# Optimization experiments

Measured on AMD Instinct MI355X. Metric: run time of the kernel, lower is better.

## Reference

```python
import math
import jax, jax.numpy as jnp
from jax import lax
import numpy as np

D_MODEL = 1024
BATCH = 16
SEQ = 256
DEPTH = 2
DEC_BATCH = 2
DEC_SEQ = 1024
PAST_LEN = 512

GRID_W = 64
HEAD_DIM = 64
MIX_A = D_MODEL // 2
MIX_B = D_MODEL // 4
MIX_C = D_MODEL - MIX_A - MIX_B
N_HEADS_A = MIX_A // (2 * HEAD_DIM)
KEY_DIM_B = HEAD_DIM
VAL_DIM_B = HEAD_DIM
N_HEADS_B = MIX_B // VAL_DIM_B
N_HEADS_C = MIX_C // HEAD_DIM
N_KV_C = N_HEADS_C // 2
GQA_GROUP = N_HEADS_C // N_KV_C
D_FF = 4 * D_MODEL
Q_BLOCK = 128
CHUNK = 64
ROPE_THETA = 10000.0
ROPE_AXIS_PAIRS = HEAD_DIM // 4
ALPHA = (2 * DEPTH) ** 0.25
BETA = (8 * DEPTH) ** -0.25
LN_EPS = 1e-6
RMS_EPS = 1e-6
F_MIN = 1e-6
PROJ_SIZES = (MIX_A, MIX_A, MIX_A,
              N_HEADS_B * KEY_DIM_B, N_HEADS_B * KEY_DIM_B,
              N_HEADS_B * KEY_DIM_B,
              N_HEADS_B * VAL_DIM_B, N_HEADS_B * VAL_DIM_B,
              MIX_C, N_KV_C * HEAD_DIM, N_KV_C * HEAD_DIM)
N_IN = sum(PROJ_SIZES)


def _layernorm(x, g, b):
    xf = x.astype(jnp.float32)
    mu = jnp.mean(xf, axis=-1, keepdims=True)
    var = jnp.mean(jnp.square(xf - mu), axis=-1, keepdims=True)
    return ((xf - mu) * lax.rsqrt(var + LN_EPS)).astype(x.dtype) * g + b


def _rmsnorm(x, g):
    xf = x.astype(jnp.float32)
    y = xf * lax.rsqrt(jnp.mean(jnp.square(xf), axis=-1, keepdims=True) + RMS_EPS)
    return y.astype(x.dtype) * g


def _axial_rope_tables(n_tokens):
    rows = n_tokens // GRID_W
    row = jnp.repeat(jnp.arange(rows, dtype=jnp.float32), GRID_W)
    col = (jnp.arange(rows * GRID_W) % GRID_W).astype(jnp.float32)
    inv = ROPE_THETA ** (-jnp.arange(ROPE_AXIS_PAIRS, dtype=jnp.float32) / ROPE_AXIS_PAIRS)
    ang = jnp.concatenate([row[:, None] * inv, col[:, None] * inv], axis=-1)
    return jnp.cos(ang), jnp.sin(ang)


def _apply_rope(x, cos, sin):
    shp = x.shape
    bshape = (1, cos.shape[0]) + (1,) * (x.ndim - 3) + (cos.shape[1],)
    c, s = cos.reshape(bshape), sin.reshape(bshape)
    xf = x.astype(jnp.float32).reshape(shp[:-1] + (HEAD_DIM // 2, 2))
    x1, x2 = xf[..., 0], xf[..., 1]
    out = jnp.stack([x1 * c - x2 * s, x1 * s + x2 * c], axis=-1)
    return out.reshape(shp).astype(x.dtype)


def _query_block_sweep(fn, q):
    B, T = q.shape[:2]
    nb = T // Q_BLOCK
    qb = jnp.moveaxis(q.reshape((B, nb, Q_BLOCK) + q.shape[2:]), 1, 0)
    out = jnp.moveaxis(lax.map(fn, qb), 0, 1)
    return out.reshape((B, T) + out.shape[3:])


def _diff_attn_block(qb, k, v, lam):
    s = jnp.einsum('bqhmd,bkhmd->bhmqk', qb, k).astype(jnp.float32) * HEAD_DIM ** -0.5
    p = jax.nn.softmax(s, axis=-1)
    w = p[:, :, 0] - lam * p[:, :, 1]
    return jnp.einsum('bhqk,bkhe->bqhe', w.astype(v.dtype), v)


def _gqa_block(qb, k, v):
    s = jnp.einsum('bqngd,bknd->bngqk', qb, k).astype(jnp.float32) * HEAD_DIM ** -0.5
    p = jax.nn.softmax(s, axis=-1).astype(v.dtype)
    return jnp.einsum('bngqk,bknd->bqngd', p, v)


def _log_forget(x, lb):
    lb = lb.astype(jnp.float32)
    f = lb + (1.0 - lb) * jax.nn.sigmoid(x.astype(jnp.float32))
    return jnp.log(jnp.maximum(f, F_MIN))


def _hgrn2_scan(q, k, v, g, s0):
    B, T, H, DK = q.shape
    DV = v.shape[-1]
    nc = T // CHUNK

    def chunks(a):
        a = a.astype(jnp.float32).reshape((B, nc, CHUNK) + a.shape[2:])
        return jnp.moveaxis(a, 1, 0)

    causal = jnp.tril(jnp.ones((CHUNK, CHUNK), dtype=bool))[None, :, :, None, None]

    def step(S, xs):
        qc, kc, vc, gc = xs
        b = jnp.cumsum(gc, axis=1)
        o_inter = jnp.einsum('bthk,bhkv->bthv', qc * jnp.exp(b), S)
        diff = b[:, :, None] - b[:, None, :]
        decay = jnp.where(causal, jnp.exp(jnp.where(causal, diff, 0.0)), 0.0)
        attn = jnp.einsum('bthk,bshk,btshk->bths', qc, kc, decay)
        o_intra = jnp.einsum('bths,bshv->bthv', attn, vc)
        b_end = b[:, -1]
        S = jnp.exp(b_end)[..., None] * S + jnp.einsum(
            'bshk,bshv->bhkv', kc * jnp.exp(b_end[:, None] - b), vc)
        return S, o_inter + o_intra

    s_fin, o = lax.scan(step, s0.astype(jnp.float32), (chunks(q), chunks(k), chunks(v), chunks(g)))
    return jnp.moveaxis(o, 0, 1).reshape(B, T, H, DV), s_fin


def _token_mixer(h, lp, li, rope, ctx):
    B, T, _ = h.shape
    z = h @ lp['w_in']
    qa, ka, va, qb, fb_f, fb_b, ib, gb, qc, kc, vc = jnp.split(
        z, np.cumsum(PROJ_SIZES)[:-1].tolist(), axis=-1)
    qa = qa.reshape(B, T, N_HEADS_A, 2, HEAD_DIM)
    ka = ka.reshape(B, T, N_HEADS_A, 2, HEAD_DIM)
    va = va.reshape(B, T, N_HEADS_A, 2 * HEAD_DIM)
    qc = _rmsnorm(qc.reshape(B, T, N_HEADS_C, HEAD_DIM), lp['qnorm_g'])
    kc = _rmsnorm(kc.reshape(B, T, N_KV_C, HEAD_DIM), lp['knorm_g'])
    vc = vc.reshape(B, T, N_KV_C, HEAD_DIM)
    if ctx is None:
        ka_all, va_all, kc_all, vc_all = ka, va, kc, vc
        s0_f = s0_b = jnp.zeros((B, N_HEADS_B, KEY_DIM_B, VAL_DIM_B), jnp.float32)
    else:
        cos, sin = rope
        qa = _apply_rope(qa, cos, sin)
        qc = _apply_rope(qc, cos, sin)
        ka_all = jnp.concatenate([_apply_rope(ka, cos, sin), ctx[0]], axis=1)
        va_all = jnp.concatenate([va, ctx[1]], axis=1)
        kc_all = jnp.concatenate([_apply_rope(kc, cos, sin), ctx[2]], axis=1)
        vc_all = jnp.concatenate([vc, ctx[3]], axis=1)
        s0_f, s0_b = ctx[4], ctx[5]

    lam_init = 0.8 - 0.6 * math.exp(-0.3 * li)
    lam = (jnp.exp(jnp.sum(lp['lam_q1'].astype(jnp.float32) * lp['lam_k1'].astype(jnp.float32)))
           - jnp.exp(jnp.sum(lp['lam_q2'].astype(jnp.float32) * lp['lam_k2'].astype(jnp.float32)))
           + lam_init)
    oa = _query_block_sweep(lambda q: _diff_attn_block(q, ka_all, va_all, lam), qa)
    oa = _rmsnorm(oa, lp['subln_g']) * (1.0 - lam_init)

    g_f = _log_forget(fb_f, lp['lb_fwd']).reshape(B, T, N_HEADS_B, KEY_DIM_B)
    g_b = _log_forget(fb_b, lp['lb_bwd']).reshape(B, T, N_HEADS_B, KEY_DIM_B)
    qb = jax.nn.silu(qb).reshape(B, T, N_HEADS_B, KEY_DIM_B)
    vb = ib.reshape(B, T, N_HEADS_B, VAL_DIM_B)
    flip = lambda a: jnp.flip(a, axis=1)
    o_f, s_f = _hgrn2_scan(qb, -jnp.expm1(g_f), vb, g_f, s0_f)
    o_b, s_b = _hgrn2_scan(flip(qb), -jnp.expm1(flip(g_b)), flip(vb), flip(g_b), s0_b)
    ob = (o_f + flip(o_b)).astype(h.dtype)
    ob = _rmsnorm(ob, lp['gnorm_g']) * jax.nn.silu(gb.reshape(B, T, N_HEADS_B, VAL_DIM_B))

    oc = _query_block_sweep(lambda q: _gqa_block(q, kc_all, vc_all),
                            qc.reshape(B, T, N_KV_C, GQA_GROUP, HEAD_DIM))

    mixed = jnp.concatenate([oa.reshape(B, T, MIX_A), ob.reshape(B, T, MIX_B),
                             oc.reshape(B, T, MIX_C)], axis=-1)
    own = (ka, va, kc, vc, s_f.astype(h.dtype), s_b.astype(h.dtype))
    return mixed @ lp['w_out'], own


def _layer(x, mod, lp, li, rope, ctx):
    sh1, sc1, g1, sh2, sc2, g2 = jnp.split(mod, 6, axis=-1)
    m, own = _token_mixer(x * (1.0 + sc1) + sh1, lp, li, rope, ctx)
    x = _layernorm(ALPHA * x + g1 * m, lp['ln1_g'], lp['ln1_b'])
    hid = jnp.square(jax.nn.relu((x * (1.0 + sc2) + sh2) @ lp['w_ff1']))
    x = _layernorm(ALPHA * x + g2 * (hid @ lp['w_ff2']), lp['ln2_g'], lp['ln2_b'])
    return x, own


def setup_inputs(seed: int = 0) -> dict:
    key = jax.random.key(seed)
    ks = jax.random.split(key, 32)
    f32 = jnp.float32
    nrm = lambda k, shape, s=1.0: s * jax.random.normal(k, shape, f32)
    return {
        'x_prompt': nrm(ks[0], (BATCH, SEQ, D_MODEL)),
        'x_sample': nrm(ks[1], (DEC_BATCH, DEC_SEQ, D_MODEL)),
        'cache_a_k': nrm(ks[2], (DEC_BATCH, DEPTH, PAST_LEN, N_HEADS_A, 2, HEAD_DIM)),
        'cache_a_v': nrm(ks[3], (DEC_BATCH, DEPTH, PAST_LEN, N_HEADS_A, 2 * HEAD_DIM)),
        'cache_c_k': nrm(ks[4], (DEC_BATCH, DEPTH, PAST_LEN, N_KV_C, HEAD_DIM)),
        'cache_c_v': nrm(ks[5], (DEC_BATCH, DEPTH, PAST_LEN, N_KV_C, HEAD_DIM)),
        'state_b_fwd': nrm(ks[6], (DEC_BATCH, DEPTH, N_HEADS_B, KEY_DIM_B, VAL_DIM_B)),
        'state_b_bwd': nrm(ks[7], (DEC_BATCH, DEPTH, N_HEADS_B, KEY_DIM_B, VAL_DIM_B)),
        'c': nrm(ks[8], (DEC_BATCH, D_MODEL)),
        'c_ctx': nrm(ks[9], (D_MODEL,)),
        'w_ada': nrm(ks[10], (DEPTH, D_MODEL, 6 * D_MODEL), 0.5 * D_MODEL ** -0.5),
        'b_ada': nrm(ks[11], (DEPTH, 6 * D_MODEL), 0.02),
        'w_in': nrm(ks[12], (DEPTH, D_MODEL, N_IN), D_MODEL ** -0.5),
        'w_out': nrm(ks[13], (DEPTH, MIX_A + MIX_B + MIX_C, D_MODEL), BETA * (MIX_A + MIX_B + MIX_C) ** -0.5),
        'lam_q1': nrm(ks[14], (DEPTH, HEAD_DIM), 0.1),
        'lam_k1': nrm(ks[15], (DEPTH, HEAD_DIM), 0.1),
        'lam_q2': nrm(ks[16], (DEPTH, HEAD_DIM), 0.1),
        'lam_k2': nrm(ks[17], (DEPTH, HEAD_DIM), 0.1),
        'subln_g': 1.0 + nrm(ks[18], (DEPTH, 2 * HEAD_DIM), 0.02),
        'lb_logits_fwd': nrm(ks[19], (DEPTH, N_HEADS_B * KEY_DIM_B), 0.5),
        'lb_logits_bwd': nrm(ks[20], (DEPTH, N_HEADS_B * KEY_DIM_B), 0.5),
        'gnorm_g': 1.0 + nrm(ks[21], (DEPTH, VAL_DIM_B), 0.02),
        'qnorm_g': 1.0 + nrm(ks[22], (DEPTH, HEAD_DIM), 0.02),
        'knorm_g': 1.0 + nrm(ks[23], (DEPTH, HEAD_DIM), 0.02),
        'ln1_g': 1.0 + nrm(ks[24], (DEPTH, D_MODEL), 0.02),
        'ln1_b': nrm(ks[25], (DEPTH, D_MODEL), 0.02),
        'ln2_g': 1.0 + nrm(ks[26], (DEPTH, D_MODEL), 0.02),
        'ln2_b': nrm(ks[27], (DEPTH, D_MODEL), 0.02),
        'w_ff1': nrm(ks[28], (DEPTH, D_MODEL, D_FF), D_MODEL ** -0.5),
        'w_ff2': nrm(ks[29], (DEPTH, D_FF, D_MODEL), BETA * D_FF ** -0.5),
    }


def reference(x_prompt, x_sample, cache_a_k, cache_a_v, cache_c_k, cache_c_v, state_b_fwd,
              state_b_bwd, c, c_ctx, w_ada, b_ada, w_in, w_out, lam_q1, lam_k1, lam_q2, lam_k2,
              subln_g, lb_logits_fwd, lb_logits_bwd, gnorm_g, qnorm_g, knorm_g, ln1_g, ln1_b,
              ln2_g, ln2_b, w_ff1, w_ff2):
    sm_f = jax.nn.softmax(lb_logits_fwd.astype(jnp.float32), axis=0)
    sm_b = jax.nn.softmax(lb_logits_bwd.astype(jnp.float32), axis=0)
# ... rest of the reference not shown
```

## Files before the change

kernel.hip:

```cpp
#include <hip/hip_runtime.h>
#include <hip/hip_cooperative_groups.h>
#include <stdint.h>
#include <stdio.h>
namespace cg = cooperative_groups;

#ifndef MULTI_LAUNCH
#define MULTI_LAUNCH 0
#endif

#define DI __device__ __forceinline__
typedef unsigned short u16;
using bf16x8 = __attribute__((ext_vector_type(8))) short;
using f32x4 = __attribute__((ext_vector_type(4))) float;
typedef __bf16 bf2_t __attribute__((ext_vector_type(2)));
typedef float f2_t __attribute__((ext_vector_type(2)));
typedef unsigned u32x4 __attribute__((ext_vector_type(4)));
typedef unsigned u32x2 __attribute__((ext_vector_type(2)));

constexpr int D = 1024, NTOK = 6144, NCTX = 4096, NIN = 3328, DFF = 4096;
constexpr float ALPHA = 1.41421356237309515f;
constexpr float LOG2E = 1.44269504088896341f;
constexpr int LDS_BYTES = 75776;
constexpr int NPHASE = 18;

// ... 17 lines not shown
constexpr size_t O_DEC = O_KV + (size_t)768 * 4096 * 4;
constexpr size_t O_MIXED = O_DEC + (size_t)768 * 64 * 4;
constexpr size_t O_XPRE1 = O_MIXED + (size_t)NTOK * 1024 * 2;
constexpr size_t O_ST1 = O_XPRE1 + (size_t)NTOK * 1024 * 4;
constexpr size_t O_XPRE2 = O_ST1 + (size_t)NTOK * 32 * 4;
constexpr size_t O_ST2 = O_XPRE2 + (size_t)NTOK * 1024 * 4;
constexpr size_t O_ABF = O_ST2 + (size_t)NTOK * 32 * 4;
constexpr size_t O_HQ = O_ABF + (size_t)NTOK * 1024 * 2;
constexpr size_t O_HGF = O_HQ + (size_t)NTOK * 256 * 4;
constexpr size_t O_HGB = O_HGF + (size_t)NTOK * 256 * 4;
constexpr size_t O_HI = O_HGB + (size_t)NTOK * 256 * 4;
constexpr size_t O_HSG = O_HI + (size_t)NTOK * 256 * 4;
constexpr size_t O_OI = O_HSG + (size_t)NTOK * 256 * 4;
constexpr size_t O_QE = O_OI + (size_t)2 * NTOK * 256 * 4;
constexpr size_t O_END1 = O_QE + (size_t)2 * NTOK * 256 * 4;
constexpr size_t O_HID = O_HQ;
constexpr size_t O_END2 = O_HID + (size_t)NTOK * 4096 * 2;
static_assert(O_END2 <= O_END1, "HID alias must fit");
static_assert(O_END1 <= (size_t)256 * 1024 * 1024, "workspace too big");

constexpr size_t OUT_YP = 0, OUT_YS = 4194304, OUT_AK = 6291456, OUT_AV = 10485760, OUT_CK = 14680064,
                 OUT_CV = 15728640, OUT_SF = 16777216, OUT_SB = 17301504;

struct P {
  const float* in[30];
  float* out;
  char* ws;
};

DI unsigned pack2(float a, float b) {
  f2_t v = {a, b};
  bf2_t r = __builtin_convertvector(v, bf2_t);
  return __builtin_bit_cast(unsigned, r);
}
DI u16 f2bf(float x) { return (u16)(pack2(x, 0.f) & 0xffffu); }
DI float ex2(float x) { return __builtin_amdgcn_exp2f(x); }
DI float siluf(float x) { return x / (1.f + expf(-x)); }
DI float shx(float v, int m) { return __shfl_xor(v, m, 64); }
DI float red16(float x) {
  x += __builtin_bit_cast(float, __builtin_amdgcn_update_dpp(0, __builtin_bit_cast(int, x), 0xB1, 0xF, 0xF, true));
  x += __builtin_bit_cast(float, __builtin_amdgcn_update_dpp(0, __builtin_bit_cast(int, x), 0x4E, 0xF, 0xF, true));
  x += __builtin_bit_cast(float, __builtin_amdgcn_update_dpp(0, __builtin_bit_cast(int, x), 0x141, 0xF, 0xF, true));
  x += __builtin_bit_cast(float, __builtin_amdgcn_update_dpp(0, __builtin_bit_cast(int, x), 0x140, 0xF, 0xF, true));
  return x;
}
DI float xor1(float x) { return __builtin_bit_cast(float, __builtin_amdgcn_update_dpp(0, __builtin_bit_cast(int, x), 0xB1, 0xF, 0xF, true)); }
DI int ltid() { int t = threadIdx.x; asm volatile("" : "+v"(t)); return t; }
#define MFMA16(a, b, c) __builtin_amdgcn_mfma_f32_16x16x32_bf16((a), (b), (c), 0, 0, 0)

DI void p0_mod(const P& p, int item, char* smem) {
  float* ssilu = (float*)smem;
  float* red = ssilu + 3072;
  const int tid = ltid();
  __syncthreads();
  for (int i = tid; i < 3072; i += 256) {
    int w = i >> 10, k = i & 1023;
    float v = (w == 0) ? p.in[9][k] : p.in[8][(w - 1) * 1024 + k];
    ssilu[i] = siluf(v);
  }
  __syncthreads();
  const int li = item / 96, j0 = (item % 96) * 64;
  const int c4 = tid & 15, kp = tid >> 4;
  const float* W = p.in[10] + (size_t)li * 1024 * 6144 + j0 + c4 * 4;
  float4 a0 = {0, 0, 0, 0}, a1 = a0, a2 = a0;
#pragma unroll 16
  for (int kk = 0; kk < 64; ++kk) {
    int k = kp * 64 + kk;
    float4 w4 = *(const float4*)(W + (size_t)k * 6144);
    float s0 = ssilu[k], s1 = ssilu[1024 + k], s2 = ssilu[2048 + k];
    a0.x += s0 * w4.x; a0.y += s0 * w4.y; a0.z += s0 * w4.z; a0.w += s0 * w4.w;
    a1.x += s1 * w4.x; a1.y += s1 * w4.y; a1.z += s1 * w4.z; a1.w += s1 * w4.w;
    a2.x += s2 * w4.x; a2.y += s2 * w4.y; a2.z += s2 * w4.z; a2.w += s2 * w4.w;
  }
  *(float4*)(red + (kp * 3 + 0) * 64 + c4 * 4) = a0;
  *(float4*)(red + (kp * 3 + 1) * 64 + c4 * 4) = a1;
  *(float4*)(red + (kp * 3 + 2) * 64 + c4 * 4) = a2;
  __syncthreads();
  if (tid < 192) {
    int w = tid >> 6, c = tid & 63;
    float s = p.in[11][li * 6144 + j0 + c];
    for (int q = 0; q < 16; ++q) s += red[(q * 3 + w) * 64 + c];
    ((float*)(p.ws + O_MODS))[(li * 3 + w) * 6144 + j0 + c] = s;
  }
}

DI void p0_rope(const P& p, int item) {
  float* R = (float*)(p.ws + O_ROPE);
  for (int i = ltid(); i < 4096; i += 256) {
    int idx = item * 4096 + i;
    int t = idx >> 5, pp = idx & 31;
    float inv = powf(10000.f, -(float)(pp & 15) / 16.f);
    float pos = (pp < 16) ? (float)(t >> 6) : (float)(t & 63);
    float ang = pos * inv;
    R[idx * 2] = cosf(ang);
    R[idx * 2 + 1] = sinf(ang);
  }
}

DI void p0_copyk(const P& p, int item, bool isA) {
  const int W = isA ? 512 : 128;
  const float* src = isA ? p.in[2] : p.in[4];
  u16* dst = (u16*)(p.ws + (isA ? O_KALAT : O_KCLAT));
  for (int i = 0; i < 4; ++i) {
    size_t e = (size_t)item * 4096 + (size_t)(ltid() + 256 * i) * 4;
    float4 v = *(const float4*)(src + e);
    int c = (int)(e % W);
    size_t r = e / W;
    int pp = (int)(r % 512);
    int bl = (int)(r / 512);
    int b = bl >> 1, li = bl & 1;
    uint2 o;
    o.x = pack2(v.x, v.y);
    o.y = pack2(v.z, v.w);
    *(uint2*)(dst + ((size_t)((li * 2 + b) * 1536 + 1024 + pp)) * W + c) = o;
  }
}

struct TDesc { const float* src; int sstride; u16* dst; int dstride; };

DI TDesc tdesc(const P& p, int t) {
  constexpr int T_IN = 1664, T_OUT = 512, T_FF1 = 2048, T_FF2 = 2048, T_AV = 256;
  TDesc d;
  if (t < T_IN) {
    int li = t / 832, r = t % 832, kt = r / 52, nt = r % 52;
    d.src = p.in[12] + (size_t)li * 1024 * NIN + (size_t)(kt * 64) * NIN + nt * 64; d.sstride = NIN;
    d.dst = (u16*)(p.ws + O_WTIN) + (size_t)li * NIN * 1024 + (size_t)(nt * 64) * 1024 + kt * 64; d.dstride = 1024;
  } else if ((t -= T_IN) < T_OUT) {
    int li = t / 256, r = t % 256, kt = r / 16, nt = r % 16;
    d.src = p.in[13] + (size_t)li * 1024 * 1024 + (size_t)(kt * 64) * 1024 + nt * 64; d.sstride = 1024;
    d.dst = (u16*)(p.ws + O_WTOUT) + (size_t)li * 1024 * 1024 + (size_t)(nt * 64) * 1024 + kt * 64; d.dstride = 1024;
  } else if ((t -= T_OUT) < T_FF1) {
    int li = t / 1024, r = t % 1024, kt = r / 64, nt = r % 64;
    d.src = p.in[28] + (size_t)li * 1024 * DFF + (size_t)(kt * 64) * DFF + nt * 64; d.sstride = DFF;
    d.dst = (u16*)(p.ws + O_WTFF1) + (size_t)li * DFF * 1024 + (size_t)(nt * 64) * 1024 + kt * 64; d.dstride = 1024;
  } else if ((t -= T_FF1) < T_FF2) {
    int li = t / 1024, r = t % 1024, kt = r / 16, nt = r % 16;
    d.src = p.in[29] + (size_t)li * DFF * 1024 + (size_t)(kt * 64) * 1024 + nt * 64; d.sstride = 1024;
    d.dst = (u16*)(p.ws + O_WTFF2) + (size_t)li * 1024 * DFF + (size_t)(nt * 64) * DFF + kt * 64; d.dstride = DFF;
  } else if ((t -= T_FF2) < T_AV) {
    int bl = t / 64, r = t % 64, pt = r / 8, ct = r % 8;
    int b = bl >> 1, li = bl & 1;
    d.src = p.in[3] + ((size_t)bl * 512 + pt * 64) * 512 + ct * 64; d.sstride = 512;
    d.dst = (u16*)(p.ws + O_VTALAT) + ((size_t)(li * 2 + b) * 512 + ct * 64) * 1536 + 1024 + pt * 64; d.dstride = 1536;
  } else {
    t -= T_AV;
    int bl = t / 16, r = t % 16, pt = r / 2, ct = r % 2;
    int b = bl >> 1, li = bl & 1;
    d.src = p.in[5] + ((size_t)bl * 512 + pt * 64) * 128 + ct * 64; d.sstride = 128;
    d.dst = (u16*)(p.ws + O_VTCLAT) + ((size_t)(li * 2 + b) * 128 + ct * 64) * 1536 + 1024 + pt * 64; d.dstride = 1536;
  }
  return d;
}

constexpr int NT_P0 = 832 + 256 + 1024 + 1024 + 320;
constexpr int NT_DEF = 832 + 256 + 1024 + 1024;
DI int tmap(int k, bool deferred) {
  if (!deferred) {
    if (k < 832) return k;
    if (k < 1088) return 1664 + (k - 832);
    if (k < 2112) return 2176 + (k - 1088);
    if (k < 3136) return 4224 + (k - 2112);
    return 6272 + (k - 3136);
  }
  if (k < 832) return 832 + k;
  if (k < 1088) return 1920 + (k - 832);
  if (k < 2112) return 3200 + (k - 1088);
  return 5248 + (k - 2112);
}
DI void run_transposes(const P& p, char* smem, int first, int step, bool deferred, int count_override = -1) {
  const int count = count_override >= 0 ? count_override : (deferred ? NT_DEF : NT_P0);
  float* tl = (float*)smem;
  const int tid = ltid();
  const int lr = tid >> 4, lc4 = tid & 15;
  const int c = tid >> 2, rs = tid & 3;
  int t = first;
  f32x4 v[4];
  TDesc cur;
  if (t < count) {
    cur = tdesc(p, tmap(t, deferred));
#pragma unroll
    for (int i = 0; i < 4; ++i) v[i] = *(const f32x4*)(cur.src + (size_t)(lr + 16 * i) * cur.sstride + lc4 * 4);
  }
  while (t < count) {
    __syncthreads();
#pragma unroll
    for (int i = 0; i < 4; ++i) {
      float* q = tl + (lr + 16 * i) * 65 + lc4 * 4;
      q[0] = v[i].x; q[1] = v[i].y; q[2] = v[i].z; q[3] = v[i].w;
    }
    const int tn = t + step;
    TDesc nxt = cur;
    if (tn < count) {
      nxt = tdesc(p, tmap(tn, deferred));
#pragma unroll
      for (int i = 0; i < 4; ++i) v[i] = *(const f32x4*)(nxt.src + (size_t)(lr + 16 * i) * nxt.sstride + lc4 * 4);
    }
    __syncthreads();
    u32x4 o0, o1;
    {
      const float* q = tl + (rs * 16) * 65 + c;
      o0.x = pack2(q[0 * 65], q[1 * 65]);   o0.y = pack2(q[2 * 65], q[3 * 65]);
      o0.z = pack2(q[4 * 65], q[5 * 65]);   o0.w = pack2(q[6 * 65], q[7 * 65]);
      o1.x = pack2(q[8 * 65], q[9 * 65]);   o1.y = pack2(q[10 * 65], q[11 * 65]);
      o1.z = pack2(q[12 * 65], q[13 * 65]); o1.w = pack2(q[14 * 65], q[15 * 65]);
    }
    u32x4* dp = (u32x4*)(cur.dst + (size_t)c * cur.dstride + rs * 16);
    dp[0] = o0;
    dp[1] = o1;
    cur = nxt;
    t = tn;
  }
}

DI void phase0(const P& p, char* smem) {
  constexpr int N_MOD = 192, N_ROPE = 8, N_AK = 256, N_CK = 64;
  constexpr int B_ROPE = N_MOD, B_AK = B_ROPE + N_ROPE, B_CK = B_AK + N_AK, B_T = B_CK + N_CK;
  constexpr int NTILES = 1664 + 512 + 2048 + 2048 + 256 + 64;
  for (int it = blockIdx.x; it < B_T; it += gridDim.x) {
    if (it < B_ROPE) p0_mod(p, it, smem);
    else if (it < B_AK) p0_rope(p, it - B_ROPE);
    else if (it < B_CK) p0_copyk(p, it - B_AK, true);
    else p0_copyk(p, it - B_CK, false);
  }
  if (gridDim.x == 512) {
    if (blockIdx.x >= 192) run_transposes(p, smem, blockIdx.x - 192, 320, false, 960);
    run_transposes(p, smem, 960 + blockIdx.x, 512, false);
  } else {
    run_transposes(p, smem, blockIdx.x, gridDim.x, false);
  }
}

struct GA {
  const float* alo;
  const float* ahi;
  const float* stats;
  const float* lng;
  const float* lnb;
  const float* mods;
  int sc_off, sh_off;
  const u16* a16;
  const u16* bt;
  int K, N;
  float* xout;
  float* sout;
  u16* hid;
};

DI void epi_inproj(const P& p, int li, f32x4 (&acc)[4][4], int R0, int C0);


template <int EPI, int MI = 4>
DI void gemm_tile(const P& p, const GA& g, int li, int m0, int n0, char* smem, u32x4 (&ra0)[4], u32x4 (&rb0)[4],
                  u32x4 (&ra1)[4], u32x4 (&rb1)[4], bool primed, int nm0, int nn0) {
  static_assert(MI == 4 || EPI == 1, "only the residual epilogue supports 96-row tiles");
  constexpr int WM = MI * 16;
  const int tid = ltid(), lane = tid & 63, wid = tid >> 6, wr = wid >> 1, wc = wid & 1;
  const int l16 = lane & 15, q4 = lane >> 4;
  u16* sA0 = (u16*)smem;
  u16* sB0 = sA0 + 128 * 72;
  u16* sA1 = sB0 + 128 * 72;
  u16* sB1 = sA1 + 128 * 72;
  float2* sStat = (float2*)(smem + 73728);
  const int K = g.K;
  const int rtype = (m0 < NCTX) ? 0 : 1 + ((m0 - NCTX) >> 10);
  const float* modv = g.mods + rtype * 6144;
  const float* fsrc = (m0 < NCTX) ? g.alo + (size_t)m0 * 1024 : g.ahi + (size_t)(m0 - NCTX) * 1024;

  if (!primed) {
    const unsigned goff_ = (unsigned)(tid >> 3) * (unsigned)g.K + (unsigned)(tid & 7) * 8u;
    const u16* ab_ = g.a16 + (size_t)m0 * g.K;
    const u16* bb_ = g.bt + (size_t)n0 * g.K;
#pragma unroll
    for (int i = 0; i < 4; ++i) {
      if (i < MI) ra0[i] = *(const u32x4*)(ab_ + (size_t)(32 * i) * g.K + goff_);
      rb0[i] = *(const u32x4*)(bb_ + (size_t)(32 * i) * g.K + goff_);
    }
    __builtin_amdgcn_sched_barrier(0);
#pragma unroll
    for (int i = 0; i < 4; ++i) {
      if (i < MI) ra1[i] = *(const u32x4*)(ab_ + (size_t)(32 * i) * g.K + 64 + goff_);
      rb1[i] = *(const u32x4*)(bb_ + (size_t)(32 * i) * g.K + 64 + goff_);
    }
    __builtin_amdgcn_sched_barrier(0);
  }
  __syncthreads();
  if constexpr (EPI == 1 || EPI == 3) {
    if (g.stats != nullptr && tid < 2 * WM) {
      const float4* sp = (const float4*)(g.stats + (size_t)(m0 + tid) * 32);
      float s1 = 0.f, s2 = 0.f;
#pragma unroll
      for (int i = 0; i < 8; ++i) {
        float4 v = sp[i];
        s1 += v.x + v.z;
        s2 += v.y + v.w;
      }
      float mu = s1 * (1.f / 1024.f);
      float var = s2 * (1.f / 1024.f) - mu * mu;
      sStat[tid] = make_float2(mu, rsqrtf(fmaxf(var, 0.f) + 1e-6f));
    }
  }

  f32x4 acc[MI][4];
#pragma unroll
  for (int i = 0; i < MI; ++i)
#pragma unroll
    for (int j = 0; j < 4; ++j) acc[i][j] = f32x4{0.f, 0.f, 0.f, 0.f};

  const unsigned goff = (unsigned)(tid >> 3) * (unsigned)K + (unsigned)(tid & 7) * 8u;
  const unsigned loff = (unsigned)(tid >> 3) * 72u + (unsigned)(tid & 7) * 8u;
  const u16* abase = g.a16 + (size_t)m0 * K;
  const u16* bbase = g.bt + (size_t)n0 * K;
#define GLOAD(RA, RB, KT)                                                        \
  _Pragma("unroll") for (int i = 0; i < 4; ++i) {                                \
    if (i < MI) RA[i] = *(const u32x4*)(abase + (size_t)(32 * i) * K + (KT) * 64 + goff); \
    RB[i] = *(const u32x4*)(bbase + (size_t)(32 * i) * K + (KT) * 64 + goff);    \
  }
#define LSTORE(SA, SB, RA, RB)                                                   \
  _Pragma("unroll") for (int i = 0; i < 4; ++i) {                                \
    if (i < MI) *(u32x4*)(SA + 32 * i * 72 + loff) = RA[i];                      \
    *(u32x4*)(SB + 32 * i * 72 + loff) = RB[i];                                  \
  }
#define COMPUTE(SA, SB)                                                          \
  _Pragma("unroll") for (int s = 0; s < 2; ++s) {                                \
    bf16x8 af[MI], bfr[4];                                                       \
    _Pragma("unroll") for (int i = 0; i < 4; ++i) {                              \
      if (i < MI) af[i] = *(const bf16x8*)(SA + (wr * WM + i * 16 + l16) * 72 + s * 32 + q4 * 8);  \
      bfr[i] = *(const bf16x8*)(SB + (wc * 64 + i * 16 + l16) * 72 + s * 32 + q4 * 8); \
    }                                                                            \
    __builtin_amdgcn_s_setprio(1);                                               \
    _Pragma("unroll") for (int i = 0; i < MI; ++i)                               \
      _Pragma("unroll") for (int j = 0; j < 4; ++j) acc[i][j] = MFMA16(af[i], bfr[j], acc[i][j]); \
    __builtin_amdgcn_s_setprio(0);                                               \
    __builtin_amdgcn_sched_barrier(0);                                           \
  }

  const int nk = K >> 6;
#define SB0 __builtin_amdgcn_sched_barrier(0)
  LSTORE(sA0, sB0, ra0, rb0);
  SB0;
  GLOAD(ra0, rb0, 2);
  SB0;
  __syncthreads();
#pragma unroll 1
  for (int kt = 0; kt < nk - 4; kt += 2) {
    SB0;
    LSTORE(sA1, sB1, ra1, rb1);
    SB0;
    GLOAD(ra1, rb1, kt + 3);
    SB0;
    COMPUTE(sA0, sB0);
    __syncthreads();
    SB0;
    LSTORE(sA0, sB0, ra0, rb0);
    SB0;
    GLOAD(ra0, rb0, kt + 4);
    SB0;
    COMPUTE(sA1, sB1);
    __syncthreads();
  }
  SB0;
  LSTORE(sA1, sB1, ra1, rb1);
  SB0;
  GLOAD(ra1, rb1, nk - 1);
  SB0;
  COMPUTE(sA0, sB0);
  __syncthreads();
  const u16* nabase = g.a16 + (size_t)nm0 * K;
  const u16* nbbase = g.bt + (size_t)nn0 * K;
  SB0;
  LSTORE(sA0, sB0, ra0, rb0);
  SB0;
  _Pragma("unroll") for (int i = 0; i < 4; ++i) {
    if (i < MI) ra0[i] = *(const u32x4*)(nabase + (size_t)(32 * i) * K + goff);
    rb0[i] = *(const u32x4*)(nbbase + (size_t)(32 * i) * K + goff);
  }
  SB0;
  COMPUTE(sA1, sB1);
  __syncthreads();
  SB0;
  LSTORE(sA1, sB1, ra1, rb1);
  SB0;
  _Pragma("unroll") for (int i = 0; i < 4; ++i) {
// ... 847 lines not shown
  const float* OI0 = (const float*)(p.ws + O_OI);
  const float* OI1 = OI0 + (size_t)NTOK * 256;
  const float* HSG = (const float*)(p.ws + O_HSG);
  u16* mixed = (u16*)(p.ws + O_MIXED);
  float gn[4];
#pragma unroll
  for (int vt = 0; vt < 4; ++vt) gn[vt] = p.in[21][li * 64 + vt * 16 + l16];
  float oi[4][4], sgv[4][4];
#pragma unroll
  for (int r = 0; r < 4; ++r) {
    const size_t off = (size_t)(row0 + 16 * w + q4 * 4 + r) * 256 + h * 64 + l16;
#pragma unroll
    for (int vt = 0; vt < 4; ++vt) {
      oi[r][vt] = OI0[off + vt * 16] + OI1[off + vt * 16];
      sgv[r][vt] = HSG[off + vt * 16];
    }
  }
#pragma unroll
  for (int r = 0; r < 4; ++r) {
    const int row = row0 + 16 * w + q4 * 4 + r;
    float val[4];
    float ss = 0.f;
#pragma unroll
    for (int vt = 0; vt < 4; ++vt) {
      val[vt] = oc[vt][r] + oi[r][vt];
      ss += val[vt] * val[vt];
    }
    ss = red16(ss);
    const float rs = rsqrtf(ss * (1.f / 64.f) + 1e-6f);
#pragma unroll
    for (int vt = 0; vt < 4; ++vt)
      mixed[(size_t)row * 1024 + 512 + h * 64 + vt * 16 + l16] = f2bf(val[vt] * rs * gn[vt] * sgv[r][vt]);
  }
}

DI void ln_apply(const P& p, const float* lo, const float* hi, const float* stats, const float* lng, const float* lnb,
                 const float* mods, int sc_off, int sh_off) {
  const int lane = ltid() & 63, wid = ltid() >> 6;
  u16* dst = (u16*)(p.ws + O_ABF);
  for (int it = blockIdx.x; it < NTOK / 4; it += gridDim.x) {
    const int row = it * 4 + wid;
    float mu = 0.f, rs = 1.f;
    if (stats != nullptr) {
      float s1 = 0.f, s2 = 0.f;
      if (lane < 16) {
        float2 v = *(const float2*)(stats + (size_t)row * 32 + lane * 2);
        s1 = v.x;
        s2 = v.y;
      }
#pragma unroll
      for (int s = 1; s < 16; s <<= 1) { s1 += shx(s1, s); s2 += shx(s2, s); }
      s1 = __shfl(s1, 0, 64);
      s2 = __shfl(s2, 0, 64);
      mu = s1 * (1.f / 1024.f);
      rs = rsqrtf(fmaxf(s2 * (1.f / 1024.f) - mu * mu, 0.f) + 1e-6f);
    }
    const float* x = row < NCTX ? lo + (size_t)row * 1024 : hi + (size_t)(row - NCTX) * 1024;
    const int rtype = row < NCTX ? 0 : 1 + ((row - NCTX) >> 10);
    const float* mv = mods + rtype * 6144;
    f32x4 xv[4], scv[4], shv[4], ggv[4], bbv[4];
#pragma unroll
    for (int i = 0; i < 4; ++i) {
      const int c = (lane + 64 * i) * 4;
      xv[i] = *(const f32x4*)(x + c);
      scv[i] = *(const f32x4*)(mv + sc_off + c);
      shv[i] = *(const f32x4*)(mv + sh_off + c);
      if (stats != nullptr) {
        ggv[i] = *(const f32x4*)(lng + c);
        bbv[i] = *(const f32x4*)(lnb + c);
      }
    }
#pragma unroll
    for (int i = 0; i < 4; ++i) {
      const int c = (lane + 64 * i) * 4;
      f32x4 v = xv[i];
      f32x4 sc = scv[i] + 1.f;
      f32x4 sh = shv[i];
      if (stats != nullptr) v = (v - mu) * rs * ggv[i] + bbv[i];
      v = v * sc + sh;
      u32x2 o;
      o.x = pack2(v.x, v.y);
      o.y = pack2(v.z, v.w);
      *(u32x2*)(dst + (size_t)row * 1024 + c) = o;
    }
  }
}

DI void final_ln(const P& p) {
  const int lane = ltid() & 63, wid = ltid() >> 6;
  const float* X = (const float*)(p.ws + O_XPRE2);
  const float* ST = (const float*)(p.ws + O_ST2);
  const float* g = p.in[26] + 1024;
  const float* bb = p.in[27] + 1024;
  for (int it = blockIdx.x; it < NTOK / 4; it += gridDim.x) {
    int row = it * 4 + wid;
    float s1 = 0.f, s2 = 0.f;
    if (lane < 16) {
      float2 v = *(const float2*)(ST + (size_t)row * 32 + lane * 2);
      s1 = v.x;
      s2 = v.y;
    }
#pragma unroll
    for (int s = 1; s < 16; s <<= 1) { s1 += shx(s1, s); s2 += shx(s2, s); }
    s1 = __shfl(s1, 0, 64);
    s2 = __shfl(s2, 0, 64);
    float mu = s1 * (1.f / 1024.f);
    float rs = rsqrtf(fmaxf(s2 * (1.f / 1024.f) - mu * mu, 0.f) + 1e-6f);
    float* out = p.out + (row < NCTX ? OUT_YP + (size_t)row * 1024 : OUT_YS + (size_t)(row - NCTX) * 1024);
    float4 xv[4], gv[4], bv[4];
#pragma unroll
    for (int i = 0; i < 4; ++i) {
      int c = (lane + 64 * i) * 4;
      xv[i] = *(const float4*)(X + (size_t)row * 1024 + c);
      gv[i] = *(const float4*)(g + c);
      bv[i] = *(const float4*)(bb + c);
    }
#pragma unroll
    for (int i = 0; i < 4; ++i) {
      int c = (lane + 64 * i) * 4;
      float4 x = xv[i];
      float4 gg = gv[i];
      float4 b4 = bv[i];
      *(float4*)(out + c) = make_float4((x.x - mu) * rs * gg.x + b4.x, (x.y - mu) * rs * gg.y + b4.y,
                                         (x.z - mu) * rs * gg.z + b4.z, (x.w - mu) * rs * gg.w + b4.w);
    }
  }
}

DI void run_phase(const P& p, int ph, char* smem, int sub = 0) {
  if (ph == 0) { phase0(p, smem); return; }
  if (ph == NPHASE - 1) { final_ln(p); return; }
  const int li = (ph - 1) >> 3, s = (ph - 1) & 7;
  float* XPRE1 = (float*)(p.ws + O_XPRE1);
  float* XPRE2 = (float*)(p.ws + O_XPRE2);
  float* ST1 = (float*)(p.ws + O_ST1);
  float* ST2 = (float*)(p.ws + O_ST2);
  GA g;
  g.mods = (const float*)(p.ws + O_MODS) + li * 3 * 6144;
  g.a16 = (const u16*)(p.ws + O_ABF); g.xout = nullptr; g.sout = nullptr; g.hid = nullptr;
  g.alo = nullptr; g.ahi = nullptr; g.stats = nullptr; g.lng = nullptr; g.lnb = nullptr; g.sc_off = 0; g.sh_off = 0;
  const float* xin_lo = li == 0 ? p.in[0] : XPRE2;
  const float* xin_hi = li == 0 ? p.in[1] : XPRE2 + (size_t)NCTX * 1024;
  const float* xin_st = li == 0 ? nullptr : ST2;
  const float* xin_g = p.in[26] + (li == 0 ? 0 : (li - 1) * 1024);
  const float* xin_b = p.in[27] + (li == 0 ? 0 : (li - 1) * 1024);
  if (s == 0) {
    ln_apply(p, xin_lo, xin_hi, xin_st, xin_g, xin_b, g.mods, 1024, 0);
  } else if (s == 1) {
    g.bt = (const u16*)(p.ws + O_WTIN) + (size_t)li * NIN * D; g.K = D; g.N = NIN;
    gemm_phase<0>(p, g, li, smem);
    if (li == 0) {
      const int xcd = blockIdx.x & 7, lb = blockIdx.x >> 3, nlb = gridDim.x >> 3;
      const int busy = 6 * (NIN >> 7) - 2 * nlb;
      if (nlb == 64 && lb >= busy) run_transposes(p, smem, (lb - busy) * 8 + xcd, (nlb - busy) * 8, true);
      else if (nlb != 64) run_transposes(p, smem, blockIdx.x, gridDim.x, true);
    }
  } else if (s == 2) {
    if (gridDim.x == 512 && sub == 0) {
      const int b = blockIdx.x;
      if (b < 128) {
        attnA_item(p, li, b, smem);
      } else if (b < 192) {
        attnC_item(p, li, b - 128, smem);
        h1_item(p, b - 128, smem);
      } else {
        const int j = b - 192;
        h1_item(p, 64 + j, smem);
        h1_item(p, 64 + 320 + j, smem);
        if (j < 64) h1_item(p, 64 + 640 + j, smem);
        else attnA_item(p, li, 128 + (j - 64), smem);
      }
    } else {
      const int it_lo = sub == 2 ? 128 : (sub == 3 ? 192 : (sub == 4 ? 960 : 0)), it_hi = sub == 1 ? 128 : (sub == 2 ? 192 : (sub == 3 ? 960 : 1216));
      for (int it = it_lo + blockIdx.x; it < it_hi; it += gridDim.x) {
        if (it >= 192 && it < 960) h1_item(p, it - 192, smem);
        else if (it >= 128 && it < 192) attnC_item(p, li, it - 128, smem);
        else attnA_item(p, li, it < 128 ? it : it - 832, smem);
      }
    }
  } else if (s == 3) {
    for (int it = blockIdx.x; it < 512; it += gridDim.x) {
      if (it < 384) h2_item(p, li, it, smem);
      else attnC_item(p, li, it - 384 + 64, smem);
    }
  } else if (s == 4) {
    g.alo = xin_lo; g.ahi = xin_hi; g.stats = xin_st; g.lng = xin_g; g.lnb = xin_b;
    g.sc_off = 2048;
    g.a16 = (const u16*)(p.ws + O_MIXED);
    g.bt = (const u16*)(p.ws + O_WTOUT) + (size_t)li * D * D; g.K = D; g.N = D;
    g.xout = XPRE1; g.sout = ST1;
    gemm_phase<1, 3>(p, g, li, smem);
  } else if (s == 5) {
    ln_apply(p, XPRE1, XPRE1 + (size_t)NCTX * 1024, ST1, p.in[24] + li * 1024, p.in[25] + li * 1024, g.mods, 4096, 3072);
  } else if (s == 6) {
    g.bt = (const u16*)(p.ws + O_WTFF1) + (size_t)li * DFF * D; g.K = D; g.N = DFF;
    g.hid = (u16*)(p.ws + O_HID);
    gemm_phase<2>(p, g, li, smem);
  } else {
    g.alo = XPRE1; g.ahi = XPRE1 + (size_t)NCTX * 1024; g.stats = ST1; g.lng = p.in[24] + li * 1024; g.lnb = p.in[25] + li * 1024;
    g.sc_off = 5120;
    g.a16 = (const u16*)(p.ws + O_HID);
    g.bt = (const u16*)(p.ws + O_WTFF2) + (size_t)li * D * DFF; g.K = DFF; g.N = D;
    g.xout = XPRE2; g.sout = ST2;
    gemm_phase<1, 3>(p, g, li, smem);
  }
}

#define XB_TMO      128
#define XB_XCNT(j)  (256  + 64 * (j))
#define XB_XSUB(j)  (1280 + 64 * (j))
#define XB_XGEN(j)  (2304 + 64 * (j))
#define XB_TOP      3328
#define XB_TOPGEN   3392
#define XCD_BAR_WORDS 3456
#define XB_SPIN_CAP (1u << 20)
#define LAS __attribute__((address_space(3)))
DI unsigned xb_ld(unsigned* p) { return __hip_atomic_load(p, __ATOMIC_RELAXED, __HIP_MEMORY_SCOPE_AGENT); }
DI unsigned xb_add(unsigned* p, unsigned v) { return __hip_atomic_fetch_add(p, v, __ATOMIC_RELAXED, __HIP_MEMORY_SCOPE_AGENT); }
DI unsigned xb_xcc_id() { return (unsigned)__builtin_amdgcn_s_getreg((3 << 11) | 20) & 0xFu; }
#define XB_SPIN(cond, bar) do { unsigned _sp = 0; while (cond) { __builtin_amdgcn_s_sleep(1); \
    if ((++_sp & 255u) == 0u) { if (xb_ld(&(bar)[XB_TMO])) break; if (_sp > XB_SPIN_CAP) { atomicAdd(&(bar)[XB_TMO], 1u); break; } } } } while (0)
struct XcdBarrier { unsigned* bar; unsigned x; volatile LAS unsigned* st; };
DI XcdBarrier xcd_barrier_post(unsigned* bar, volatile LAS unsigned* st) {
  XcdBarrier b; b.bar = bar; b.x = xb_xcc_id(); b.st = st;
  if (threadIdx.x == 0) (void)xb_add(&bar[XB_XCNT(b.x)], 1u);
  return b;
}
DI void xcd_barrier_complete(unsigned* bar, unsigned x, unsigned& nloc, unsigned& nx) {
  const unsigned G = gridDim.x * gridDim.y * gridDim.z;
  unsigned sum, cnt, mine, sp = 0u;
  for (;;) {
    sum = 0u; cnt = 0u; mine = 0u;
#pragma unroll
    for (unsigned j = 0; j < 16; ++j) { const unsigned c = xb_ld(&bar[XB_XCNT(j)]); sum += c; cnt += (c > 0u) ? 1u : 0u; mine = (j == x) ? c : mine; }
    if (sum == G) break;
    __builtin_amdgcn_s_sleep(1);
    if ((++sp & 255u) == 0u) { if (xb_ld(&bar[XB_TMO])) break; if (sp > XB_SPIN_CAP) { atomicAdd(&bar[XB_TMO], 1u); break; } }
  }
  nloc = mine > 0u ? mine : 1u; nx = cnt > 0u ? cnt : 1u;
}
DI void xcd_barrier(const XcdBarrier& b) {
  asm volatile("s_waitcnt vmcnt(0)" ::: "memory");
  __syncthreads();
  if (threadIdx.x == 0) {
    unsigned* bar = b.bar;
    __builtin_amdgcn_s_waitcnt(0);
    unsigned nloc = b.st[0], nx = b.st[1];
    if (nloc == 0u) { xcd_barrier_complete(bar, b.x, nloc, nx); b.st[0] = nloc; b.st[1] = nx; }
    const unsigned old = xb_add(&bar[XB_XSUB(b.x)], 1u);
    const unsigned gen = old / nloc;
    if (old + 1u == (gen + 1u) * nloc) {
      __builtin_amdgcn_fence(__ATOMIC_RELEASE, "agent");
      asm volatile("s_waitcnt vmcnt(0)" ::: "memory");
      const unsigned og = xb_add(&bar[XB_TOP], 1u);
      const unsigned tg = og / nx;
      if (og + 1u == (tg + 1u) * nx) xb_add(&bar[XB_TOPGEN], 1u);
      else XB_SPIN(xb_ld(&bar[XB_TOPGEN]) == tg, bar);
      __builtin_amdgcn_fence(__ATOMIC_ACQUIRE, "agent");
      xb_add(&bar[XB_XGEN(b.x)], 1u);
      asm volatile("s_waitcnt vmcnt(0)" ::: "memory");
    } else {
      XB_SPIN(xb_ld(&bar[XB_XGEN(b.x)]) == gen, bar);
      __builtin_amdgcn_fence(__ATOMIC_ACQUIRE, "agent");
      asm volatile("s_waitcnt vmcnt(0)" ::: "memory");
    }
  }
  __syncthreads();
}
constexpr size_t O_BAR = O_END1;
static_assert(O_BAR + XCD_BAR_WORDS * 4 <= (size_t)256 * 1024 * 1024, "barrier words must fit");

#if !MULTI_LAUNCH
__global__ void __launch_bounds__(256, 2) mega_kernel(P p) {
  extern __shared__ __attribute__((aligned(16))) char smem[];
  cg::grid_group grid = cg::this_grid();
  if (p.ws == nullptr) grid.sync();
  if (threadIdx.x == 0) *(uint4*)(smem + LDS_BYTES - 16) = make_uint4(0u, 0u, 0u, 0u);
  __syncthreads();
  XcdBarrier xb = xcd_barrier_post((unsigned*)(p.ws + O_BAR), (volatile LAS unsigned*)(smem + LDS_BYTES - 16));
  run_phase(p, 0, smem); xcd_barrier(xb);
  run_phase(p, 1, smem); xcd_barrier(xb);
  run_phase(p, 2, smem); xcd_barrier(xb);
  run_phase(p, 3, smem); xcd_barrier(xb);
  run_phase(p, 4, smem); xcd_barrier(xb);
  run_phase(p, 5, smem); xcd_barrier(xb);
  run_phase(p, 6, smem); xcd_barrier(xb);
  run_phase(p, 7, smem); xcd_barrier(xb);
  run_phase(p, 8, smem); xcd_barrier(xb);
  run_phase(p, 9, smem); xcd_barrier(xb);
  run_phase(p, 10, smem); xcd_barrier(xb);
  run_phase(p, 11, smem); xcd_barrier(xb);
  run_phase(p, 12, smem); xcd_barrier(xb);
  run_phase(p, 13, smem); xcd_barrier(xb);
  run_phase(p, 14, smem); xcd_barrier(xb);
  run_phase(p, 15, smem); xcd_barrier(xb);
  run_phase(p, 16, smem); xcd_barrier(xb);
  run_phase(p, 17, smem);
}
#define MAIN_KERNEL mega_kernel
#else
template <int PH>
__global__ void __launch_bounds__(256, 2) phase_kernel(P p, int sub) {
  extern __shared__ __attribute__((aligned(16))) char smem[];
  run_phase(p, PH, smem, sub);
}
typedef void (*phase_fn)(P, int);
static phase_fn phase_table[NPHASE] = {phase_kernel<0>, phase_kernel<1>, phase_kernel<2>, phase_kernel<3>, phase_kernel<4>, phase_kernel<5>,
                                       phase_kernel<6>, phase_kernel<7>, phase_kernel<8>, phase_kernel<9>, phase_kernel<10>, phase_kernel<11>,
                                       phase_kernel<12>, phase_kernel<13>, phase_kernel<14>, phase_kernel<15>, phase_kernel<16>, phase_kernel<17>};
#define MAIN_KERNEL phase_kernel<2>
#endif

extern "C" void kernel_launch(void* const* d_in, const int* in_sizes, int n_in, void* d_out, int out_size, void* d_ws,
                              size_t ws_size, hipStream_t stream) {
  static int grid_blocks = 0;
  if (!grid_blocks) {
    int dev = 0, cus = 0, per_cu = 0;
    (void)hipGetDevice(&dev);
    (void)hipDeviceGetAttribute(&cus, hipDeviceAttributeMultiprocessorCount, dev);
    (void)hipFuncSetAttribute((const void*)MAIN_KERNEL, hipFuncAttributeMaxDynamicSharedMemorySize, LDS_BYTES);
    (void)hipOccupancyMaxActiveBlocksPerMultiprocessor(&per_cu, MAIN_KERNEL, 256, LDS_BYTES);
    if (per_cu > 2) per_cu = 2;
    if (per_cu < 1) per_cu = 1;
    grid_blocks = cus * per_cu;
  }
// ... 21 lines not shown
```

Baseline: 842.4 us.

## Defer FFN weight transposes into the per-layer attention phase

Phase 0 previously transposed all weight tiles, including the FF1/FF2 weights for both layers. It now transposes only the input-projection and attention-value tiles, and each layer's FFN weight transposes move into that layer's attention/recurrence phase. In the 512-block path they run on the blocks that carry the HGRN work items. This shortens the startup phase and hides transpose traffic behind the less saturated phase-2 work, though it adds load to blocks that may already sit on the phase's critical path.

```diff
diff --git a/kernel.hip b/kernel.hip
--- a/kernel.hip
+++ b/kernel.hip
@@ -193,23 +193,23 @@
   return d;
 }
 
-constexpr int NT_P0 = 832 + 256 + 1024 + 1024 + 320;
-constexpr int NT_DEF = 832 + 256 + 1024 + 1024;
-DI int tmap(int k, bool deferred) {
-  if (!deferred) {
+DI int tcount(int mode) { return mode == 0 ? 832 + 256 + 320 : (mode == 1 ? 832 + 256 : 2048); }
+DI int tmap(int k, int mode) {
+  if (mode == 0) {
     if (k < 832) return k;
     if (k < 1088) return 1664 + (k - 832);
-    if (k < 2112) return 2176 + (k - 1088);
-    if (k < 3136) return 4224 + (k - 2112);
-    return 6272 + (k - 3136);
-  }
-  if (k < 832) return 832 + k;
-  if (k < 1088) return 1920 + (k - 832);
-  if (k < 2112) return 3200 + (k - 1088);
-  return 5248 + (k - 2112);
-}
-DI void run_transposes(const P& p, char* smem, int first, int step, bool deferred, int count_override = -1) {
-  const int count = count_override >= 0 ? count_override : (deferred ? NT_DEF : NT_P0);
+    return 6272 + (k - 1088);
+  }
+  if (mode == 1) {
+    if (k < 832) return 832 + k;
+    return 1920 + (k - 832);
+  }
+  const int li = mode - 2;
+  if (k < 1024) return 2176 + li * 1024 + k;
+  return 4224 + li * 1024 + (k - 1024);
+}
+DI void run_transposes(const P& p, char* smem, int first, int step, int deferred, int count_override = -1) {
+  const int count = count_override >= 0 ? count_override : tcount(deferred);
   float* tl = (float*)smem;
   const int tid = ltid();
   const int lr = tid >> 4, lc4 = tid & 15;
@@ -263,12 +263,7 @@
     else if (it < B_CK) p0_copyk(p, it - B_AK, true);
     else p0_copyk(p, it - B_CK, false);
   }
-  if (gridDim.x == 512) {
-    if (blockIdx.x >= 192) run_transposes(p, smem, blockIdx.x - 192, 320, false, 960);
-    run_transposes(p, smem, 960 + blockIdx.x, 512, false);
-  } else {
-    run_transposes(p, smem, blockIdx.x, gridDim.x, false);
-  }
+  run_transposes(p, smem, blockIdx.x, gridDim.x, 0);
 }
 
 struct GA {
@@ -1422,8 +1417,8 @@
     if (li == 0) {
       const int xcd = blockIdx.x & 7, lb = blockIdx.x >> 3, nlb = gridDim.x >> 3;
       const int busy = 6 * (NIN >> 7) - 2 * nlb;
-      if (nlb == 64 && lb >= busy) run_transposes(p, smem, (lb - busy) * 8 + xcd, (nlb - busy) * 8, true);
-      else if (nlb != 64) run_transposes(p, smem, blockIdx.x, gridDim.x, true);
+      if (nlb == 64 && lb >= busy) run_transposes(p, smem, (lb - busy) * 8 + xcd, (nlb - busy) * 8, 1);
+      else if (nlb != 64) run_transposes(p, smem, blockIdx.x, gridDim.x, 1);
     }
   } else if (s == 2) {
     if (gridDim.x == 512 && sub == 0) {
@@ -1439,8 +1434,10 @@
         h1_item(p, 64 + 320 + j, smem);
         if (j < 64) h1_item(p, 64 + 640 + j, smem);
         else attnA_item(p, li, 128 + (j - 64), smem);
+        run_transposes(p, smem, j, 320, 2 + li);
       }
     } else {
+      if (sub == 0) run_transposes(p, smem, blockIdx.x, gridDim.x, 2 + li);
       const int it_lo = sub == 2 ? 128 : (sub == 3 ? 192 : (sub == 4 ? 960 : 0)), it_hi = sub == 1 ? 128 : (sub == 2 ? 192 : (sub == 3 ? 960 : 1216));
       for (int it = it_lo + blockIdx.x; it < it_hi; it += gridDim.x) {
         if (it >= 192 && it < 960) h1_item(p, it - 192, smem);
```

Result: faster. 818.3 us (-2.9%).
